# Performance work log

Hardware: AMD Instinct MI355X
Metric: run time of the kernel (lower is better)

## Reference

```python
"""Bidirectional hybrid encoder trunk: DEPTH post-norm (DeepNorm) layers, each one parallel mixer sub-layer.

Each layer runs three token mixers in parallel on the same normalised stream x (B, S, D).
  A: 2-D neighbourhood attention on a (ROWS x GRID_W) token grid with a learned 2-D relative position bias.
  B: grouped-query attention with per-head RMS-normed q/k and 2-D axial rotary (row / column), no mask.
  C: chunked gMLP spatial gating u * (W_s LN(v) + b) with a full (bidirectional) 128x128 W_s per channel group.
One combined input projection feeds all three mixers, their SiLU gate paths and the merge gates.
Each branch output is multiplied by SiLU(z_branch), projected to D_MODEL, weighted by a per-channel
sigmoid gate from the input, and the branches are summed. One output projection follows.
Residual: x <- LayerNorm(alpha * x + sublayer(x)) with alpha = (2*DEPTH)^(1/4).
Inputs: x (BATCH, SEQ, D_MODEL) float32 plus per-layer parameters stacked on a leading DEPTH axis.
Output: (BATCH, SEQ, D_MODEL).
"""
import jax, jax.numpy as jnp
from jax import lax

D_MODEL = 1024
BATCH = 8
SEQ = 2048
DEPTH = 2

GRID_W = 64
HEAD_DIM = 64
NA_HEADS = D_MODEL // 128
NA_WIDTH = NA_HEADS * HEAD_DIM
NA_KH_MAX = 8
NA_KW = 16
GQA_HEADS = D_MODEL // 128
GQA_KV_HEADS = max(1, GQA_HEADS // 4)
GQA_WIDTH = GQA_HEADS * HEAD_DIM
GQA_KV_WIDTH = GQA_KV_HEADS * HEAD_DIM
Q_BLOCK = 128
ROPE_THETA = 10000.0
ROPE_AXIS_DIM = HEAD_DIM // 2
SG_WIDTH = D_MODEL // 2
SG_GROUPS = SG_WIDTH // HEAD_DIM
SG_CHUNK = 128
N_BRANCH = 3
LN_EPS = 1e-5
RMS_EPS = 1e-6
DEEPNORM_ALPHA = (2.0 * DEPTH) ** 0.25
DEEPNORM_BETA = (8.0 * DEPTH) ** -0.25
IN_SPLITS = (NA_WIDTH, NA_WIDTH, NA_WIDTH, NA_WIDTH,
             GQA_WIDTH, GQA_KV_WIDTH, GQA_KV_WIDTH, GQA_WIDTH,
             SG_WIDTH, SG_WIDTH, SG_WIDTH,
             N_BRANCH * D_MODEL)
IN_WIDTH = 4 * NA_WIDTH + 2 * GQA_WIDTH + 2 * GQA_KV_WIDTH + 3 * SG_WIDTH + N_BRANCH * D_MODEL


def _split_points():
    pts, acc = [], 0
    for w in IN_SPLITS[:-1]:
        acc += w
        pts.append(acc)
    return pts


def layer_norm(x, g, b):
    xf = x.astype(jnp.float32)
    mu = jnp.mean(xf, axis=-1, keepdims=True)
    var = jnp.mean(jnp.square(xf - mu), axis=-1, keepdims=True)
    return ((xf - mu) * lax.rsqrt(var + LN_EPS)).astype(x.dtype) * g + b


def rms_norm(x, g):
    xf = x.astype(jnp.float32)
    ms = jnp.mean(jnp.square(xf), axis=-1, keepdims=True)
    return (xf * lax.rsqrt(ms + RMS_EPS)).astype(x.dtype) * g


def axial_rope_tables(s):
    t = jnp.arange(s)
    row = (t // GRID_W).astype(jnp.float32)
    col = (t % GRID_W).astype(jnp.float32)
    freqs = ROPE_THETA ** (-jnp.arange(0, ROPE_AXIS_DIM, 2, dtype=jnp.float32) / ROPE_AXIS_DIM)
    ang = jnp.concatenate([row[:, None] * freqs, col[:, None] * freqs], axis=-1)
    return jnp.cos(ang), jnp.sin(ang)


def apply_rope(x, cos, sin):
    xf = x.astype(jnp.float32).reshape(*x.shape[:-1], HEAD_DIM // 2, 2)
    x0, x1 = xf[..., 0], xf[..., 1]
    c = cos[None, :, None, :]
    s = sin[None, :, None, :]
    out = jnp.stack([x0 * c - x1 * s, x0 * s + x1 * c], axis=-1)
    return out.reshape(x.shape).astype(x.dtype)


def neighbourhood_attention(q, k, v, rpb):
    b, s, h, dh = q.shape
    rows = s // GRID_W
    kh = min(NA_KH_MAX, rows)
    r = jnp.arange(rows)
    row_start = jnp.clip(r - kh // 2, 0, rows - kh)
    key_rows = row_start[:, None] + jnp.arange(kh)[None, :]
    c = jnp.arange(GRID_W)
    col_start = jnp.clip(c - NA_KW // 2, 0, GRID_W - NA_KW)
    col_valid = (c[None, :] >= col_start[:, None]) & (c[None, :] < col_start[:, None] + NA_KW)
    qg = q.reshape(b, rows, GRID_W, h, dh)
    kg = k.reshape(b, rows, GRID_W, h, dh)[:, key_rows]
    vg = v.reshape(b, rows, GRID_W, h, dh)[:, key_rows]
    scores = jnp.einsum('brqhd,brjkhd->bhrqjk', qg, kg).astype(jnp.float32) * (dh ** -0.5)
    row_off = key_rows - r[:, None] + (NA_KH_MAX - 1)
    col_off = jnp.clip(c[None, :] - c[:, None] + (NA_KW - 1), 0, 2 * NA_KW - 2)
    bias = rpb[:, row_off[:, None, :, None], col_off[None, :, None, :]]
    scores = scores + bias.astype(jnp.float32)
    scores = jnp.where(col_valid[:, None, :], scores, jnp.float32(-1e30))
    shp = scores.shape
    p = jax.nn.softmax(scores.reshape(b, h, rows, GRID_W, kh * GRID_W), axis=-1)
    p = p.reshape(shp).astype(v.dtype)
    out = jnp.einsum('bhrqjk,brjkhd->brqhd', p, vg)
    return out.reshape(b, s, h * dh)


def gqa_attention(q, k, v):
    b, s, hq, dh = q.shape
    hkv = k.shape[2]
    grp = hq // hkv
    nblk = s // Q_BLOCK
    qb = q.reshape(b, nblk, Q_BLOCK, hkv, grp, dh).transpose(1, 0, 2, 3, 4, 5)
    scale = dh ** -0.5

    def block(qi):
        sc = jnp.einsum('bqkgd,bskd->bkgqs', qi, k).astype(jnp.float32) * scale
        p = jax.nn.softmax(sc, axis=-1).astype(v.dtype)
        return jnp.einsum('bkgqs,bskd->bqkgd', p, v)

    out = lax.map(block, qb)
    return out.transpose(1, 0, 2, 3, 4, 5).reshape(b, s, hq * dh)


def spatial_gating(u, v, ln_g, ln_b, w_s, b_s):
    b, s, wc = u.shape
    vn = layer_norm(v, ln_g, ln_b)
    vc = vn.reshape(b, s // SG_CHUNK, SG_CHUNK, SG_GROUPS, wc // SG_GROUPS)
    mixed = jnp.einsum('gmn,bcngd->bcmgd', w_s, vc) + b_s.T[None, None, :, :, None]
    return u * mixed.reshape(b, s, wc)


def hybrid_layer(x, w_in, b_in, na_rpb, q_norm_g, k_norm_g, sg_ln_g, sg_ln_b, sg_w, sg_b,
                 w_br_a, w_br_b, w_br_c, w_out, b_out, ln_g, ln_b, rope_cos, rope_sin):
    b, s, d = x.shape
    hcat = x @ w_in + b_in
    (na_q, na_k, na_v, na_z, gq_q, gq_k, gq_v, gq_z,
     sg_u, sg_v, sg_z, gates) = jnp.split(hcat, _split_points(), axis=-1)

    y_a = neighbourhood_attention(na_q.reshape(b, s, NA_HEADS, HEAD_DIM),
                                  na_k.reshape(b, s, NA_HEADS, HEAD_DIM),
                                  na_v.reshape(b, s, NA_HEADS, HEAD_DIM), na_rpb)
    p_a = (y_a * jax.nn.silu(na_z)) @ w_br_a

    q = apply_rope(rms_norm(gq_q.reshape(b, s, GQA_HEADS, HEAD_DIM), q_norm_g), rope_cos, rope_sin)
    k = apply_rope(rms_norm(gq_k.reshape(b, s, GQA_KV_HEADS, HEAD_DIM), k_norm_g), rope_cos, rope_sin)
    y_b = gqa_attention(q, k, gq_v.reshape(b, s, GQA_KV_HEADS, HEAD_DIM))
    p_b = (y_b * jax.nn.silu(gq_z)) @ w_br_b

    y_c = spatial_gating(sg_u, sg_v, sg_ln_g, sg_ln_b, sg_w, sg_b)
    p_c = (y_c * jax.nn.silu(sg_z)) @ w_br_c

    g = jax.nn.sigmoid(gates.reshape(b, s, N_BRANCH, d))
    merged = g[:, :, 0] * p_a + g[:, :, 1] * p_b + g[:, :, 2] * p_c
    sub = merged @ w_out + b_out
    return layer_norm(DEEPNORM_ALPHA * x + sub, ln_g, ln_b)


def setup_inputs(seed: int = 0) -> dict:
    key = jax.random.key(seed)
    ks = jax.random.split(key, 20)
    L, D = DEPTH, D_MODEL

    def nrm(k, shape, scale):
        return jax.random.normal(k, shape, jnp.float32) * scale

    return {
        "x": nrm(ks[0], (BATCH, SEQ, D), 1.0),
        "ln_in_g": 1.0 + nrm(ks[1], (D,), 0.02),
        "ln_in_b": nrm(ks[2], (D,), 0.02),
        "w_in": nrm(ks[3], (L, D, IN_WIDTH), D ** -0.5),
        "b_in": nrm(ks[4], (L, IN_WIDTH), 0.02),
        "na_rpb": nrm(ks[5], (L, NA_HEADS, 2 * NA_KH_MAX - 1, 2 * NA_KW - 1), 0.1),
        "q_norm_g": 1.0 + nrm(ks[6], (L, HEAD_DIM), 0.02),
        "k_norm_g": 1.0 + nrm(ks[7], (L, HEAD_DIM), 0.02),
        "sg_ln_g": 1.0 + nrm(ks[8], (L, SG_WIDTH), 0.02),
        "sg_ln_b": nrm(ks[9], (L, SG_WIDTH), 0.02),
        "sg_w": nrm(ks[10], (L, SG_GROUPS, SG_CHUNK, SG_CHUNK), SG_CHUNK ** -0.5),
        "sg_b": 1.0 + nrm(ks[11], (L, SG_GROUPS, SG_CHUNK), 0.02),
        "w_br_a": nrm(ks[12], (L, NA_WIDTH, D), NA_WIDTH ** -0.5),
        "w_br_b": nrm(ks[13], (L, GQA_WIDTH, D), GQA_WIDTH ** -0.5),
        "w_br_c": nrm(ks[14], (L, SG_WIDTH, D), SG_WIDTH ** -0.5),
        "w_out": nrm(ks[15], (L, D, D), (D ** -0.5) * DEEPNORM_BETA),
        "b_out": nrm(ks[16], (L, D), 0.02),
        "ln_post_g": 1.0 + nrm(ks[17], (L, D), 0.02),
        "ln_post_b": nrm(ks[18], (L, D), 0.02),
    }


def reference(x, ln_in_g, ln_in_b, w_in, b_in, na_rpb, q_norm_g, k_norm_g, sg_ln_g, sg_ln_b,
              sg_w, sg_b, w_br_a, w_br_b, w_br_c, w_out, b_out, ln_post_g, ln_post_b):
    s = x.shape[1]
    rope_cos, rope_sin = axial_rope_tables(s)
    h = layer_norm(x, ln_in_g, ln_in_b)
    for l in range(DEPTH):
        h = hybrid_layer(h, w_in[l], b_in[l], na_rpb[l], q_norm_g[l], k_norm_g[l],
                         sg_ln_g[l], sg_ln_b[l], sg_w[l], sg_b[l],
                         w_br_a[l], w_br_b[l], w_br_c[l], w_out[l], b_out[l],
                         ln_post_g[l], ln_post_b[l], rope_cos, rope_sin)
    return h
```

## Files before the change

### kernel.hip

```cpp
#include <hip/hip_runtime.h>
#include <hip/hip_cooperative_groups.h>
#include <cstdio>
#include <cstdint>
namespace cg = cooperative_groups;
namespace pg8 {
#define PG8_LAS __attribute__((address_space(3)))
typedef unsigned short bf16_t;
typedef short bf16x8 __attribute__((ext_vector_type(8)));
typedef float f32x4 __attribute__((ext_vector_type(4)));
typedef unsigned u32x4 __attribute__((ext_vector_type(4)));
constexpr int BM = 256, BK = 64, HALF = 128, HTB = HALF * BK * 2  , STAGE_BYTES = 8 * HTB, NXCD = 8, WGM = 8;

__host__ __device__ __forceinline__ int lds_byte(int r, int c) { const int st = (r >> 4) * 2 + (c >> 5), rr = r & 15, cc = c & 31, ob = rr * 64 + cc * 2; return st * 1024 + (ob ^ (((ob >> 9) & 1) << 5)); }
__host__ __device__ __forceinline__ void stage_rc(int b, int& R, int& C) { const int st = b / 1024, sb = b % 1024, swz = sb ^ (((sb >> 9) & 1) << 5); R = (st >> 1) * 16 + swz / 64; C = (st & 1) * 32 + (swz % 64) / 2; }
__host__ __device__ __forceinline__ int perm32(int rho) { const int n = rho >> 4, i = rho & 15; return 8 * (i >> 2) + 4 * n + (i & 3); }

struct Unit { int pm, pn; };
struct Gemm { const bf16_t* A; const bf16_t* Bt; int M, N, K, lda, ldb; };

struct StaticOrder {
    int nM, nN, nwg, G, c;
    __host__ __device__ void init(int M, int N, int G_, int c_) { nM = M / BM; nN = N / BM; nwg = nM * nN; G = G_; c = c_; }
    __host__ __device__ bool next(int i, Unit& u) const {
        const long L = (long)i * G + c; if (L >= nwg) return false;
// ... 518 lines not shown
constexpr size_t WS_WOUT = 38 * MiB;
constexpr size_t WS_SGW = 42 * MiB;
constexpr size_t WS_XN = 44 * MiB;
constexpr size_t WS_QU = 76 * MiB;
constexpr size_t WS_REST = 124 * MiB;
constexpr size_t WS_END = 229 * MiB;
constexpr int RING_OFF = 0;
constexpr int LDS_BYTES = 163840;
constexpr int MISC_OFF = LDS_BYTES - 64;
constexpr size_t WS_BAR = 228 * MiB;

#define GAS __attribute__((address_space(1)))
#define LAS __attribute__((address_space(3)))
typedef unsigned short bf16;
typedef unsigned v4u __attribute__((ext_vector_type(4)));
typedef unsigned v2u __attribute__((ext_vector_type(2)));
typedef float f32x4 __attribute__((ext_vector_type(4)));
typedef short bf16x8 __attribute__((ext_vector_type(8)));
#define LDS_WAIT() asm volatile("s_waitcnt lgkmcnt(0)" ::: "memory")
__device__ __forceinline__ unsigned f2bf(float f) { unsigned u = __builtin_bit_cast(unsigned, f); return (u + 0x7fffu + ((u >> 16) & 1u)) >> 16; }
__device__ __forceinline__ unsigned pk2(float lo, float hi) { return f2bf(lo) | (f2bf(hi) << 16); }
__device__ __forceinline__ float bflo(unsigned w) { return __uint_as_float(w << 16); }
__device__ __forceinline__ float bfhi(unsigned w) { return __uint_as_float(w & 0xffff0000u); }
__device__ __forceinline__ float wave_sum(float v) {
#pragma unroll
    for (int o = 1; o < 64; o <<= 1) v += __shfl_xor(v, o);
    return v;
}
__host__ __device__ __forceinline__ int v2l(int vc) {
    if (vc < 512) return vc;
    if (vc < 1024) return vc - 512 + 2048;
    if (vc < 1536) return vc - 1024 + 3328;
    if (vc < 2048) return vc - 1536 + 512;
    if (vc < 2560) return vc - 2048 + 1024;
    if (vc < 3072) return vc - 2560 + 1536;
    if (vc < 3200) return vc - 3072 + 2560;
    if (vc < 3328) return vc - 3200 + 2688;
    if (vc < 3840) return vc - 3328 + 2816;
    return vc;
}
__device__ __forceinline__ void transpose_item(const float* W, int N, int k0, int n0, bf16* WT, int ldt, int dst_row0, int kofs, LAS float* scr, int lane) {
    float tv[32];
#pragma unroll
    for (int i = 0; i < 32; ++i) tv[i] = __builtin_nontemporal_load(W + (size_t)(k0 + 2 * i + (lane >> 5)) * N + n0 + (lane & 31));
#pragma unroll
    for (int i = 0; i < 32; ++i) scr[(2 * i + (lane >> 5)) * 33 + (lane & 31)] = tv[i];
    LDS_WAIT(); asm volatile("" ::: "memory");
    const int c = lane & 7;
#pragma unroll
    for (int j = 0; j < 4; ++j) { const int n = (lane >> 3) + 8 * j; const LAS float* s = scr + (8 * c) * 33 + n;
        v4u o; o.x = pk2(s[0 * 33], s[1 * 33]); o.y = pk2(s[2 * 33], s[3 * 33]); o.z = pk2(s[4 * 33], s[5 * 33]); o.w = pk2(s[6 * 33], s[7 * 33]);
        *(GAS v4u*)(WT + (size_t)(dst_row0 + n) * ldt + kofs + k0 + 8 * c) = o; }
    LDS_WAIT(); asm volatile("" ::: "memory");
}
template <int NR> __device__ __forceinline__ void ln_rows(const float* xbase, int m0, int stride, int mmax, const float* g, const float* bta, float* obase, bf16* bbase, int lane, bool wr_en = true) {
    f32x4 v[NR][4]; float s[NR];
#pragma unroll
    for (int r = 0; r < NR; ++r) { const int m = min(m0 + r * stride, mmax - 1); const GAS f32x4* xr = (const GAS f32x4*)(xbase + (size_t)m * D) + lane; s[r] = 0.f;
#pragma unroll
        for (int j = 0; j < 4; ++j) v[r][j] = xr[64 * j]; }
#pragma unroll
    for (int r = 0; r < NR; ++r)
#pragma unroll
        for (int j = 0; j < 4; ++j) s[r] += (v[r][j].x + v[r][j].y) + (v[r][j].z + v[r][j].w);
#pragma unroll
    for (int o = 1; o < 64; o <<= 1)
#pragma unroll
        for (int r = 0; r < NR; ++r) s[r] += __shfl_xor(s[r], o);
    float s2[NR];
#pragma unroll
    for (int r = 0; r < NR; ++r) { const float mean = s[r] * (1.f / D); s2[r] = 0.f;
#pragma unroll
        for (int j = 0; j < 4; ++j) { v[r][j] = v[r][j] - mean; s2[r] += (v[r][j].x * v[r][j].x + v[r][j].y * v[r][j].y) + (v[r][j].z * v[r][j].z + v[r][j].w * v[r][j].w); } }
#pragma unroll
    for (int o = 1; o < 64; o <<= 1)
#pragma unroll
        for (int r = 0; r < NR; ++r) s2[r] += __shfl_xor(s2[r], o);
#pragma unroll
    for (int j = 0; j < 4; ++j) { const f32x4 gg = ((const GAS f32x4*)g)[lane + 64 * j], bb = ((const GAS f32x4*)bta)[lane + 64 * j];
#pragma unroll
        for (int r = 0; r < NR; ++r) { const int m = m0 + r * stride; const float rstd = 1.f / sqrtf(s2[r] * (1.f / D) + LN_EPS); const f32x4 y = v[r][j] * rstd * gg + bb;
            if (wr_en && m < mmax) { ((GAS f32x4*)(obase + (size_t)m * D) + lane)[64 * j] = y; v2u w; w.x = pk2(y.x, y.y); w.y = pk2(y.z, y.w); ((GAS v2u*)(bbase + (size_t)m * D) + lane)[64 * j] = w; } } }
}

#define RLX_AGENT __ATOMIC_RELAXED, __HIP_MEMORY_SCOPE_AGENT
#define XB_TMO      128
#define XB_XCNT(j)  (256  + 64 * (j))
#define XB_XSUB(j)  (1280 + 64 * (j))
#define XB_XGEN(j)  (2304 + 64 * (j))
#define XB_TOP      3328
#define XB_TOPGEN   3392
#define XCD_BAR_WORDS 3456
#define XB_SPIN_CAP (1u << 18)

__device__ __forceinline__ unsigned xb_ld(unsigned* p)              { return __hip_atomic_load(p, __ATOMIC_RELAXED, __HIP_MEMORY_SCOPE_AGENT); }
__device__ __forceinline__ unsigned xb_add(unsigned* p, unsigned v) { return __hip_atomic_fetch_add(p, v, __ATOMIC_RELAXED, __HIP_MEMORY_SCOPE_AGENT); }
__device__ __forceinline__ unsigned xb_xcc_id() { return (unsigned)__builtin_amdgcn_s_getreg((3 << 11) | 20) & 0xFu; }
#define XB_SPIN(cond, bar) do { unsigned _sp = 0; while (cond) { __builtin_amdgcn_s_sleep(1); \
    if ((++_sp & 255u) == 0u) { if (xb_ld(&(bar)[XB_TMO])) break; if (_sp > XB_SPIN_CAP) { atomicAdd(&(bar)[XB_TMO], 1u); break; } } } } while (0)

struct XcdBarrier {
    unsigned* bar; unsigned x;
    volatile LAS unsigned* st;
};

__device__ __forceinline__ XcdBarrier xcd_barrier_post(unsigned* bar, volatile LAS unsigned* st) {
    XcdBarrier b; b.bar = bar; b.x = xb_xcc_id(); b.st = st;
    if (threadIdx.x == 0) (void)xb_add(&bar[XB_XCNT(b.x)], 1u);
    return b;
}
__device__ __forceinline__ void xcd_barrier_complete(unsigned* bar, unsigned x, unsigned& nloc, unsigned& nx) {
    const unsigned G = gridDim.x * gridDim.y * gridDim.z;
    unsigned sum, cnt, mine, sp = 0u;
    for (;;) {
        sum = 0u; cnt = 0u; mine = 0u;
#pragma unroll
        for (unsigned j = 0; j < 16; ++j) { const unsigned c = xb_ld(&bar[XB_XCNT(j)]); sum += c; cnt += (c > 0u) ? 1u : 0u; mine = (j == x) ? c : mine; }
        if (sum == G) break;
        __builtin_amdgcn_s_sleep(1);
        if ((++sp & 255u) == 0u) { if (xb_ld(&bar[XB_TMO])) break; if (sp > XB_SPIN_CAP) { atomicAdd(&bar[XB_TMO], 1u); break; } }
    }
    nloc = mine > 0u ? mine : 1u; nx = cnt > 0u ? cnt : 1u;
}

__device__ __forceinline__ void xcd_barrier(const XcdBarrier& b) {
    asm volatile("s_waitcnt vmcnt(0)" ::: "memory");
    __syncthreads();
    if (threadIdx.x == 0) {
        unsigned* bar = b.bar;
        __builtin_amdgcn_s_waitcnt(0);
        unsigned nloc = b.st[0], nx = b.st[1];
        if (nloc == 0u) { xcd_barrier_complete(bar, b.x, nloc, nx); b.st[0] = nloc; b.st[1] = nx; }
        const unsigned old = xb_add(&bar[XB_XSUB(b.x)], 1u);
        const unsigned gen = old / nloc;
        if (old + 1u == (gen + 1u) * nloc) {
            __builtin_amdgcn_fence(__ATOMIC_RELEASE, "agent");
            asm volatile("s_waitcnt vmcnt(0)" ::: "memory");
            const unsigned og = xb_add(&bar[XB_TOP], 1u);
            const unsigned tg = og / nx;
            if (og + 1u == (tg + 1u) * nx) xb_add(&bar[XB_TOPGEN], 1u);
            else XB_SPIN(xb_ld(&bar[XB_TOPGEN]) == tg, bar);
            __builtin_amdgcn_fence(__ATOMIC_ACQUIRE, "agent");
            xb_add(&bar[XB_XGEN(b.x)], 1u);
            asm volatile("s_waitcnt vmcnt(0)" ::: "memory");
        } else {
            XB_SPIN(xb_ld(&bar[XB_XGEN(b.x)]) == gen, bar);
            __builtin_amdgcn_fence(__ATOMIC_ACQUIRE, "agent");
            asm volatile("s_waitcnt vmcnt(0)" ::: "memory");
        }
    }
    __syncthreads();
}

constexpr int NA_K = 0, NA_V = 65536, NA_MS = 131072, NA_ML = NA_MS + 4 * 16 * 68 * 4, NA_RP = NA_ML + 8 * 32 * 4, NA_END = NA_RP + 480 * 4;
static_assert(NA_END <= LDS_BYTES, "NA LDS map");
__device__ __forceinline__ void na_stage_write(LAS unsigned char* lds, int slot, int key, int dc, v4u kv, v4u vv) {
    *(LAS v4u*)(lds + NA_K + slot * 8192 + key * 128 + ((dc ^ (key & 7)) << 4)) = kv;
    LAS unsigned char* vb = lds + NA_V + slot * 8192 + (dc * 8) * 128 + (key & 7) * 2; const int kc = key >> 3;
#pragma unroll
    for (int e = 0; e < 4; ++e) {
        *(LAS unsigned short*)(vb + (2 * e) * 128 + ((kc ^ (2 * e)) << 4)) = (unsigned short)(vv[e] & 0xffffu);
        *(LAS unsigned short*)(vb + (2 * e + 1) * 128 + ((kc ^ (2 * e + 1)) << 4)) = (unsigned short)(vv[e] >> 16); }
}
__device__ __forceinline__ void na_unit(LAS unsigned char* lds, int b, int h, int oct, bf16* QU, const bf16* REST, const float* rpb, bool wr_en) {
    int tid_ = threadIdx.x; asm volatile("" : "+v"(tid_)); const int tid = tid_, lane = tid & 63, wid = __builtin_amdgcn_readfirstlane(tid >> 6), fr = lane & 15, fq = lane >> 4;
    const int qb = wid & 3, kh = wid >> 2, c0 = 16 * qb, w0 = min(max(16 * qb - 8, 0), 32);
    bf16* Qb = QU + (size_t)b * SEQ * QUP + h * 64;
    const bf16* Kb = REST + (size_t)b * SEQ * RESTP + h * 64; const bf16* Vb = Kb + 512; const bf16* Zb = Kb + 1024;
    LAS float* RP = (LAS float*)(lds + NA_RP); LAS float* ML = (LAS float*)(lds + NA_ML); LAS float* MS = (LAS float*)(lds + NA_MS);
    if (tid < 465) RP[tid] = rpb[h * 465 + tid] * LOG2E;
    const int skey = tid >> 3, sdc = tid & 7;
    int rs = min(max(8 * oct - 4, 0), 24);
#pragma unroll
    for (int half = 0; half < 2; ++half) { v4u kv[4], vv[4];
#pragma unroll
        for (int j = 0; j < 4; ++j) { const int kr = rs + half * 4 + j; const size_t off = (size_t)(kr * 64 + skey) * RESTP + sdc * 8; kv[j] = *(const v4u*)(Kb + off); vv[j] = *(const v4u*)(Vb + off); }
#pragma unroll
        for (int j = 0; j < 4; ++j) { const int kr = rs + half * 4 + j; na_stage_write(lds, kr & 7, skey, sdc, kv[j], vv[j]); } }
    __syncthreads();
    for (int i = 0; i < 8; ++i) {
        const int r = 8 * oct + i;
        const int rs_next = (i < 7) ? min(max(r + 1 - 4, 0), 24) : rs; const bool adv = rs_next > rs;
        v4u pk = (v4u){0u, 0u, 0u, 0u}, pv = pk;
        if (adv) { const size_t off = (size_t)((rs_next + 7) * 64 + skey) * RESTP + sdc * 8; pk = *(const v4u*)(Kb + off); pv = *(const v4u*)(Vb + off); }
        const bf16* qp = Qb + (size_t)(r * 64 + c0 + fr) * QUP + fq * 8;
        const bf16x8 q0 = *(const bf16x8*)qp, q1 = *(const bf16x8*)(qp + 32);
        const int c = c0 + fr, cs = min(max(c - 8, 0), 48);
        float sc[4][8]; float mx = -1e30f;
        const int keya = w0 + 8 * (fr >> 2) + (fr & 3);
#pragma unroll
        for (int jr = 0; jr < 4; ++jr) { const int kr = rs + kh * 4 + jr, slot = kr & 7;
            const LAS unsigned char* kb = lds + NA_K + slot * 8192;
            const int ka = keya, kbk = keya + 4;
            const bf16x8 a0 = *(const LAS bf16x8*)(kb + ka * 128 + ((fq ^ (ka & 7)) << 4)), a1 = *(const LAS bf16x8*)(kb + ka * 128 + (((4 + fq) ^ (ka & 7)) << 4));
            const bf16x8 b0 = *(const LAS bf16x8*)(kb + kbk * 128 + ((fq ^ (kbk & 7)) << 4)), b1 = *(const LAS bf16x8*)(kb + kbk * 128 + (((4 + fq) ^ (kbk & 7)) << 4));
            f32x4 sa = (f32x4){0.f, 0.f, 0.f, 0.f}, sb = sa;
            sa = __builtin_amdgcn_mfma_f32_16x16x32_bf16(a0, q0, sa, 0, 0, 0); sa = __builtin_amdgcn_mfma_f32_16x16x32_bf16(a1, q1, sa, 0, 0, 0);
            sb = __builtin_amdgcn_mfma_f32_16x16x32_bf16(b0, q0, sb, 0, 0, 0); sb = __builtin_amdgcn_mfma_f32_16x16x32_bf16(b1, q1, sb, 0, 0, 0);
            const LAS float* rprow = RP + (kr - r + 7) * 31 + 15 - c;
#pragma unroll
            for (int jj = 0; jj < 8; ++jj) { const int k = w0 + 8 * fq + jj; const bool ok = (k >= cs) && (k < cs + 16);
                const float s = (jj < 4 ? sa[jj] : sb[jj - 4]) + (ok ? rprow[k] : 0.f);
                sc[jr][jj] = ok ? s : -1e30f; mx = fmaxf(mx, sc[jr][jj]); } }
        mx = fmaxf(mx, __shfl_xor(mx, 16)); mx = fmaxf(mx, __shfl_xor(mx, 32));
        float ls = 0.f; bf16x8 pa[4];
#pragma unroll
        for (int jr = 0; jr < 4; ++jr) { float p[8];
#pragma unroll
            for (int jj = 0; jj < 8; ++jj) { p[jj] = __builtin_amdgcn_exp2f(sc[jr][jj] - mx); ls += p[jj]; }
            v4u w; w.x = pk2(p[0], p[1]); w.y = pk2(p[2], p[3]); w.z = pk2(p[4], p[5]); w.w = pk2(p[6], p[7]); pa[jr] = __builtin_bit_cast(bf16x8, w); }
        ls += __shfl_xor(ls, 16); ls += __shfl_xor(ls, 32);
        f32x4 o[4];
#pragma unroll
        for (int db = 0; db < 4; ++db) { o[db] = (f32x4){0.f, 0.f, 0.f, 0.f}; const int d = 16 * db + fr;
#pragma unroll
            for (int jr = 0; jr < 4; ++jr) { const int slot = (rs + kh * 4 + jr) & 7;
                const bf16x8 vb = *(const LAS bf16x8*)(lds + NA_V + slot * 8192 + d * 128 + ((((w0 >> 3) + fq) ^ (d & 7)) << 4));
                o[db] = __builtin_amdgcn_mfma_f32_16x16x32_bf16(pa[jr], vb, o[db], 0, 0, 0); } }
        if (fq == 0) { ML[wid * 32 + fr] = mx; ML[wid * 32 + 16 + fr] = ls; }
        if (kh == 1) {
#pragma unroll
            for (int db = 0; db < 4; ++db)
#pragma unroll
                for (int j = 0; j < 4; ++j) MS[(qb * 16 + 4 * fq + j) * 68 + 16 * db + fr] = o[db][j]; }
        __syncthreads();
        if (adv) na_stage_write(lds, (rs_next + 7) & 7, skey, sdc, pk, pv);
        if (kh == 0) {
#pragma unroll
            for (int j = 0; j < 4; ++j) { const int q = 4 * fq + j;
                const float m0 = ML[wid * 32 + q], l0 = ML[wid * 32 + 16 + q], m1 = ML[(wid + 4) * 32 + q], l1 = ML[(wid + 4) * 32 + 16 + q];
                const float mt = fmaxf(m0, m1), a0 = __builtin_amdgcn_exp2f(m0 - mt), a1 = __builtin_amdgcn_exp2f(m1 - mt), inv = 1.0f / (l0 * a0 + l1 * a1);
                const size_t tok = (size_t)(r * 64 + c0 + q);
#pragma unroll
                for (int db = 0; db < 4; ++db) { const int d = 16 * db + fr;
                    const float ov = (o[db][j] * a0 + MS[(qb * 16 + q) * 68 + d] * a1) * inv;
                    const float z = __uint_as_float((unsigned)Zb[tok * RESTP + d] << 16);
                    if (wr_en) Qb[tok * QUP + d] = (bf16)f2bf(ov * z); } } }
        __syncthreads();
        rs = rs_next;
    }
}

__device__ __forceinline__ void sg_unit(LAS unsigned char* lds, int b, int chunk, int gh, bf16* QU, const bf16* REST, const float* lng, const float* lnb, const bf16* sgw, const float* sgb, bool wr_en) {
    int tid_ = threadIdx.x; asm volatile("" : "+v"(tid_)); const int tid = tid_, lane = tid & 63, wid = __builtin_amdgcn_readfirstlane(tid >> 6), fr = lane & 15, fq = lane >> 4;
    const size_t tok0 = (size_t)b * SEQ + chunk * 128;
    const bf16* Vp = REST + tok0 * RESTP + 2304; const bf16* Zp = REST + tok0 * RESTP + 2816; bf16* Up = QU + tok0 * QUP + 1024;
    {
        f32x4 g0 = *(const f32x4*)(lng + lane * 8), g1 = *(const f32x4*)(lng + lane * 8 + 4), b0 = *(const f32x4*)(lnb + lane * 8), b1 = *(const f32x4*)(lnb + lane * 8 + 4);
        const bool mine = (lane >> 5) == gh; const int cl0 = (lane & 31) * 8;
        for (int i = 0; i < 16; ++i) { const int n = wid * 16 + i;
            const v4u raw = *(const v4u*)(Vp + (size_t)n * RESTP + lane * 8);
            float x[8];
#pragma unroll
            for (int e = 0; e < 4; ++e) { x[2 * e] = bflo(raw[e]); x[2 * e + 1] = bfhi(raw[e]); }
            float s = 0.f;
#pragma unroll
            for (int e = 0; e < 8; ++e) s += x[e];
            const float mean = wave_sum(s) * (1.0f / 512.0f); float s2 = 0.f;
#pragma unroll
            for (int e = 0; e < 8; ++e) { x[e] -= mean; s2 += x[e] * x[e]; }
            const float rstd = 1.f / sqrtf(wave_sum(s2) * (1.0f / 512.0f) + LN_EPS);
            if (mine) {
#pragma unroll
                for (int e = 0; e < 8; ++e) { const float y = x[e] * rstd * (e < 4 ? g0[e] : g1[e - 4]) + (e < 4 ? b0[e] : b1[e - 4]); const int cl = cl0 + e;
                    *(LAS unsigned short*)(lds + cl * 256 + (((n >> 3) ^ (cl & 15)) << 4) + (n & 7) * 2) = (unsigned short)f2bf(y); } }
        }
    }
    __syncthreads();
    {
        const int gl = wid & 3, g = 4 * gh + gl, mh = wid >> 2;
        const bf16* Wg = sgw + (size_t)g * 128 * 128;
        f32x4 acc[4][4];
#pragma unroll
        for (int db = 0; db < 4; ++db)
#pragma unroll
            for (int mb = 0; mb < 4; ++mb) acc[db][mb] = (f32x4){0.f, 0.f, 0.f, 0.f};
#pragma unroll
        for (int ks = 0; ks < 4; ++ks) { bf16x8 af[4], bfr[4];
#pragma unroll
            for (int db = 0; db < 4; ++db) { const int cl = gl * 64 + 16 * db + fr; af[db] = *(const LAS bf16x8*)(lds + cl * 256 + (((ks * 4 + fq) ^ (cl & 15)) << 4)); }
#pragma unroll
            for (int mb = 0; mb < 4; ++mb) bfr[mb] = *(const bf16x8*)(Wg + (size_t)(64 * mh + 16 * mb + fr) * 128 + ks * 32 + fq * 8);
#pragma unroll
            for (int db = 0; db < 4; ++db)
#pragma unroll
                for (int mb = 0; mb < 4; ++mb) acc[db][mb] = __builtin_amdgcn_mfma_f32_16x16x32_bf16(af[db], bfr[mb], acc[db][mb], 0, 0, 0); }
#pragma unroll
        for (int mb = 0; mb < 4; ++mb) { const int m = 64 * mh + 16 * mb + fr; const float bs = sgb[g * 128 + m];
#pragma unroll
            for (int db = 0; db < 4; ++db) { const int c = 64 * g + 16 * db + 4 * fq;
                const v2u uu = *(const v2u*)(Up + (size_t)m * QUP + c), zz = *(const v2u*)(Zp + (size_t)m * RESTP + c); const f32x4 a = acc[db][mb];
                v2u w; w.x = pk2(bflo(uu.x) * (a[0] + bs) * bflo(zz.x), bfhi(uu.x) * (a[1] + bs) * bfhi(zz.x)); w.y = pk2(bflo(uu.y) * (a[2] + bs) * bflo(zz.y), bfhi(uu.y) * (a[3] + bs) * bfhi(zz.y));
                if (wr_en) *(v2u*)(Up + (size_t)m * QUP + c) = w; } }
    }
    __syncthreads();
}
struct Args {
    const float *x, *ln_in_g, *ln_in_b, *w_in, *b_in, *na_rpb, *q_norm_g, *k_norm_g, *sg_ln_g, *sg_ln_b, *sg_w, *sg_b, *w_br_a, *w_br_b, *w_br_c, *w_out, *b_out, *ln_post_g, *ln_post_b;
    float* out; unsigned char* ws; int force; int pad;
};
#ifndef PROBE
#define PROBE 0
#endif
typedef const __attribute__((address_space(4))) Args* KArgs;
__device__ __forceinline__ KArgs kargs() { KArgs p = (KArgs)__builtin_amdgcn_kernarg_segment_ptr(); asm volatile("" : "+s"(p)); return p; }
#define WSP(off) ((unsigned char*)kargs()->ws + (off))
__global__ void __launch_bounds__(NWAVES * 64, 2) mega_fwd(Args a_unused) {
    extern __shared__ __attribute__((aligned(16))) unsigned char lds_raw[];
    cg::grid_group grid = cg::this_grid();
    LAS unsigned char* lds = (LAS unsigned char*)lds_raw;
    const int tid = threadIdx.x, lane = tid & 63, wave = __builtin_amdgcn_readfirstlane(tid >> 6);
    const int G = gridDim.x, bx = blockIdx.x; const int vcu = (G % 8 == 0) ? (bx % 8) * (G / 8) + bx / 8 : bx;
    if (tid < 16) ((LAS unsigned*)(lds + MISC_OFF))[tid] = 0u;
    if (bx == 0) { unsigned* barw = (unsigned*)WSP(WS_BAR); for (int i = tid; i < XCD_BAR_WORDS; i += NWAVES * 64) barw[i] = 0u; }
    __syncthreads();
    const int gw = vcu * NWAVES + wave, NGW = G * NWAVES;
#define BIASV ((float*)WSP(WS_BIASV))
#define WIN ((bf16*)WSP(WS_WIN))
#define WBR ((bf16*)WSP(WS_WBR))
#define WOUT ((bf16*)WSP(WS_WOUT))
#define SGW ((bf16*)WSP(WS_SGW))
#define XN ((bf16*)WSP(WS_XN))
#define QU ((bf16*)WSP(WS_QU))
#define REST ((bf16*)WSP(WS_REST))
#define GT REST
#define H (kargs()->out)

#define GRID_BAR() do { XcdBarrier b_; b_.bar = (unsigned*)WSP(WS_BAR); b_.x = xb_xcc_id(); b_.st = (volatile LAS unsigned*)(lds + MISC_OFF); xcd_barrier(b_); } while (0)
#ifndef SKIPMASK
#define SKIPMASK 0
#endif
#define SKIP(b) (SKIPMASK != 0 && pass == 0 && ((SKIPMASK) & (b)))
    { constexpr int pass = 0;
    if (!SKIP(1)) for (int rep = 0; rep < ((PROBE & 64) ? 2 : 1); ++rep) {
        LAS float* scr = (LAS float*)(lds + wave * 16384);
        constexpr int I_IN = 16 * (INW / 32), I_BR = 8 * 32, I_OUT = 16 * 32;
        constexpr int PER_L = I_IN + 3 * I_BR + I_OUT, NITEMS = DEPTH * PER_L;
        for (int it = gw; it < NITEMS; it += NGW) {
            const int l = it / PER_L; int r = it % PER_L;
            if (r < I_IN) { const int kb = r / (INW / 32), pb = r % (INW / 32);
                const int tile = pb >> 3, wblk = pb & 7, bj = wblk >> 2, wc = wblk & 3; const int vc0 = tile * 256 + wc * 64 + bj * 32;
                transpose_item(kargs()->w_in + (size_t)l * D * INW, INW, 64 * kb, v2l(vc0), WIN + (size_t)l * INW * D, D, 32 * pb, 0, scr, lane); continue; }
            r -= I_IN;
            if (r < 3 * I_BR) { const int br = r / I_BR, q = r % I_BR, kb = q / 32, nb = q % 32; const float* W = (br == 0 ? kargs()->w_br_a : br == 1 ? kargs()->w_br_b : kargs()->w_br_c) + (size_t)l * 512 * D;
                transpose_item(W, D, 64 * kb, 32 * nb, WBR + (size_t)l * D * 1536, 1536, 32 * nb, 512 * br, scr, lane); continue; }
            r -= 3 * I_BR;
            { const int kb = r / 32, nb = r % 32; transpose_item(kargs()->w_out + (size_t)l * D * D, D, 64 * kb, 32 * nb, WOUT + (size_t)l * D * D, D, 32 * nb, 0, scr, lane); }
        }
        const int gt = (vcu * NWAVES + wave) * 64 + lane, NGT = NGW * 64;
        for (int i = gt; i < DEPTH * 8 * 128 * 128 / 2; i += NGT) { const float2 v = ((const float2*)kargs()->sg_w)[i]; ((unsigned*)SGW)[i] = pk2(v.x, v.y); }
        for (int i = gt; i < DEPTH * INW; i += NGT) { const int l = i / INW, p = i % INW; BIASV[i] = kargs()->b_in[l * INW + v2l(p)]; }
        for (int m = gw; m < M; m += 4 * NGW) ln_rows<4>(kargs()->x, m, NGW, M, kargs()->ln_in_g, kargs()->ln_in_b, H, XN, lane);
    }
    if (pass > 0) GRID_BAR();
    if (pass == 0) {
    grid.sync();
    (void)xcd_barrier_post((unsigned*)WSP(WS_BAR), (volatile LAS unsigned*)(lds + MISC_OFF));
    }

    { constexpr int l = 0;
#ifndef NO_P1
        if (!SKIP(2)) for (int rep = 0; rep < ((PROBE & 16) ? 2 : 1); ++rep) {
            pg8::Gemm g{XN, WIN + (size_t)l * INW * D, M, NMIX, D, D, D}; pg8::StaticOrder S; S.init(M, NMIX, G, bx);
            pg8::EpiIn E{QU, REST, BIASV + l * INW, kargs()->q_norm_g + l * 64, kargs()->k_norm_g + l * 64};
            pg8::gemm_phase<pg8::EpiIn, pg8::StaticOrder, true, true>(lds + RING_OFF, g, S, E);
        }
#endif
        GRID_BAR();
        {
            const attn_body::AttnTensors AT{(const attn_body::bf16*)(QU + 512), (const attn_body::bf16*)(REST + 1536), (const attn_body::bf16*)(REST + 1664), (const attn_body::bf16*)(REST + 1792), (attn_body::bf16*)(QU + 512)};
#ifndef NO_ATT
            if (!SKIP(4)) for (int rep = 0; rep < ((PROBE & 8) ? 2 : 1); ++rep) { attn_body::attn_phase<8>((char*)lds_raw + RING_OFF, AT, vcu, G, (rep == ((PROBE & 8) ? 1 : 0)) || (kargs()->force != 0)); __syncthreads(); }
#endif
            __syncthreads();
#ifndef NO_NA
            if (!SKIP(8)) for (int rep = 0; rep < ((PROBE & 2) ? 2 : 1); ++rep)
            for (int U = vcu; U < BATCH * 8 * 4; U += G) na_unit(lds, U >> 5, (U >> 2) & 7, U & 3, QU, REST, kargs()->na_rpb + (size_t)l * 8 * 465, (rep == ((PROBE & 2) ? 1 : 0)) || (kargs()->force != 0));
#endif
            __syncthreads();
#ifndef NO_SG
            if (!SKIP(16)) for (int rep = 0; rep < ((PROBE & 4) ? 2 : 1); ++rep)
            for (int U = vcu; U < BATCH * 16 * 2; U += G) sg_unit(lds, U >> 5, (U >> 1) & 15, U & 1, QU, REST, kargs()->sg_ln_g + l * 512, kargs()->sg_ln_b + l * 512, SGW + (size_t)l * 8 * 128 * 128, kargs()->sg_b + l * 8 * 128, (rep == ((PROBE & 4) ? 1 : 0)) || (kargs()->force != 0));
#endif
        }
        GRID_BAR();
#ifndef NO_P1B
        if (!SKIP(32)) for (int rep = 0; rep < ((PROBE & 32) ? 2 : 1); ++rep) {
            pg8::Gemm g{XN, WIN + (size_t)l * INW * D + (size_t)NMIX * D, M, NGATE, D, D, D}; pg8::StaticOrder S; S.init(M, NGATE, G, bx);
            pg8::EpiGate E{GT, BIASV + l * INW + NMIX};
            pg8::gemm_phase<pg8::EpiGate, pg8::StaticOrder, true, true>(lds + RING_OFF, g, S, E);
        }
#endif
        GRID_BAR();
#ifndef NO_P3
        if (!SKIP(64)) for (int rep = 0; rep < ((PROBE & 32) ? 2 : 1); ++rep) {
            pg8::Gemm g{QU, WBR + (size_t)l * D * 1536, M, D, 1536, 1536, 1536}; pg8::StaticOrder S; S.init(M, D, G, bx);
            pg8::EpiMerge E{GT, XN};
            pg8::gemm_phase<pg8::EpiMerge, pg8::StaticOrder, true, true>(lds + RING_OFF, g, S, E);
        }
#endif
        GRID_BAR();
#ifndef NO_P4
        if (!SKIP(128)) for (int rep = 0; rep < ((PROBE & 128) ? 2 : 1); ++rep) {
            pg8::Gemm g{XN, WOUT + (size_t)l * D * D, M, D, D, D, D}; pg8::StaticOrder S; S.init(M, D, G, bx);
            pg8::EpiOut E{H, kargs()->b_out + l * D, ALPHA, (rep == ((PROBE & 128) ? 1 : 0)) || (kargs()->force != 0)};
            pg8::gemm_phase<pg8::EpiOut, pg8::StaticOrder, true, true>(lds + RING_OFF, g, S, E);
        }
#endif
        GRID_BAR();
        if (!SKIP(256)) for (int rep = 0; rep < ((PROBE & 256) ? 2 : 1); ++rep)
        for (int m = gw; m < M; m += 4 * NGW) ln_rows<4>(H, m, NGW, M, kargs()->ln_post_g + l * D, kargs()->ln_post_b + l * D, H, XN, lane, (rep == ((PROBE & 256) ? 1 : 0)) || (kargs()->force != 0));
        if (l + 1 < DEPTH) GRID_BAR();
        if (PROBE & 1) { for (int i = 0; i < 6; ++i) GRID_BAR(); }
    }
    { constexpr int l = 1;
#ifndef NO_P1
        if (!SKIP(2)) for (int rep = 0; rep < ((PROBE & 16) ? 2 : 1); ++rep) {
            pg8::Gemm g{XN, WIN + (size_t)l * INW * D, M, NMIX, D, D, D}; pg8::StaticOrder S; S.init(M, NMIX, G, bx);
            pg8::EpiIn E{QU, REST, BIASV + l * INW, kargs()->q_norm_g + l * 64, kargs()->k_norm_g + l * 64};
            pg8::gemm_phase<pg8::EpiIn, pg8::StaticOrder, true, true>(lds + RING_OFF, g, S, E);
        }
#endif
        GRID_BAR();
        {
            const attn_body::AttnTensors AT{(const attn_body::bf16*)(QU + 512), (const attn_body::bf16*)(REST + 1536), (const attn_body::bf16*)(REST + 1664), (const attn_body::bf16*)(REST + 1792), (attn_body::bf16*)(QU + 512)};
#ifndef NO_ATT
            if (!SKIP(4)) for (int rep = 0; rep < ((PROBE & 8) ? 2 : 1); ++rep) { attn_body::attn_phase<8>((char*)lds_raw + RING_OFF, AT, vcu, G, (rep == ((PROBE & 8) ? 1 : 0)) || (kargs()->force != 0)); __syncthreads(); }
#endif
            __syncthreads();
#ifndef NO_NA
            if (!SKIP(8)) for (int rep = 0; rep < ((PROBE & 2) ? 2 : 1); ++rep)
            for (int U = vcu; U < BATCH * 8 * 4; U += G) na_unit(lds, U >> 5, (U >> 2) & 7, U & 3, QU, REST, kargs()->na_rpb + (size_t)l * 8 * 465, (rep == ((PROBE & 2) ? 1 : 0)) || (kargs()->force != 0));
#endif
            __syncthreads();
#ifndef NO_SG
            if (!SKIP(16)) for (int rep = 0; rep < ((PROBE & 4) ? 2 : 1); ++rep)
            for (int U = vcu; U < BATCH * 16 * 2; U += G) sg_unit(lds, U >> 5, (U >> 1) & 15, U & 1, QU, REST, kargs()->sg_ln_g + l * 512, kargs()->sg_ln_b + l * 512, SGW + (size_t)l * 8 * 128 * 128, kargs()->sg_b + l * 8 * 128, (rep == ((PROBE & 4) ? 1 : 0)) || (kargs()->force != 0));
#endif
        }
        GRID_BAR();
#ifndef NO_P1B
        if (!SKIP(32)) for (int rep = 0; rep < ((PROBE & 32) ? 2 : 1); ++rep) {
            pg8::Gemm g{XN, WIN + (size_t)l * INW * D + (size_t)NMIX * D, M, NGATE, D, D, D}; pg8::StaticOrder S; S.init(M, NGATE, G, bx);
            pg8::EpiGate E{GT, BIASV + l * INW + NMIX};
            pg8::gemm_phase<pg8::EpiGate, pg8::StaticOrder, true, true>(lds + RING_OFF, g, S, E);
// ... 48 lines not shown
```

Baseline: 1.241 ms.

## Prefetch NA queries, stage NA output through LDS, batch SG layernorm loads

In the neighbourhood-attention unit, the next row's Q fragments and the current row's Z gate are fetched ahead of the compute. The output is written to an LDS tile and then stored as coalesced 16-byte vectors multiplied by Z, replacing scattered scalar bf16 loads and stores. The spatial-gating layernorm now loads all 16 rows up front and reduces four rows at once with a single-pass mean/variance. The gating epilogue hoists its U/Z loads ahead of the math. Together these aim to cut global-memory latency and uncoalesced traffic, at the cost of more registers and LDS and a slightly less accurate E[x²]−mean² variance.

```diff
diff --git a/kernel.hip b/kernel.hip
--- a/kernel.hip
+++ b/kernel.hip
@@ -694,7 +694,7 @@
     __syncthreads();
 }
 
-constexpr int NA_K = 0, NA_V = 65536, NA_MS = 131072, NA_ML = NA_MS + 4 * 16 * 68 * 4, NA_RP = NA_ML + 8 * 32 * 4, NA_END = NA_RP + 480 * 4;
+constexpr int NA_K = 0, NA_V = 65536, NA_MS = 131072, NA_ML = NA_MS + 4 * 16 * 68 * 4, NA_RP = NA_ML + 8 * 32 * 4, NA_YT = NA_RP + 480 * 4, NA_END = NA_YT + 64 * 144;
 static_assert(NA_END <= LDS_BYTES, "NA LDS map");
 __device__ __forceinline__ void na_stage_write(LAS unsigned char* lds, int slot, int key, int dc, v4u kv, v4u vv) {
     *(LAS v4u*)(lds + NA_K + slot * 8192 + key * 128 + ((dc ^ (key & 7)) << 4)) = kv;
@@ -710,6 +710,7 @@
     bf16* Qb = QU + (size_t)b * SEQ * QUP + h * 64;
     const bf16* Kb = REST + (size_t)b * SEQ * RESTP + h * 64; const bf16* Vb = Kb + 512; const bf16* Zb = Kb + 1024;
     LAS float* RP = (LAS float*)(lds + NA_RP); LAS float* ML = (LAS float*)(lds + NA_ML); LAS float* MS = (LAS float*)(lds + NA_MS);
+    LAS unsigned char* YT = lds + NA_YT;
     if (tid < 465) RP[tid] = rpb[h * 465 + tid] * LOG2E;
     const int skey = tid >> 3, sdc = tid & 7;
     int rs = min(max(8 * oct - 4, 0), 24);
@@ -719,14 +720,17 @@
         for (int j = 0; j < 4; ++j) { const int kr = rs + half * 4 + j; const size_t off = (size_t)(kr * 64 + skey) * RESTP + sdc * 8; kv[j] = *(const v4u*)(Kb + off); vv[j] = *(const v4u*)(Vb + off); }
 #pragma unroll
         for (int j = 0; j < 4; ++j) { const int kr = rs + half * 4 + j; na_stage_write(lds, kr & 7, skey, sdc, kv[j], vv[j]); } }
+    bf16x8 q0, q1;
+    { const bf16* qp = Qb + (size_t)((8 * oct) * 64 + c0 + fr) * QUP + fq * 8; q0 = *(const bf16x8*)qp; q1 = *(const bf16x8*)(qp + 32); }
     __syncthreads();
     for (int i = 0; i < 8; ++i) {
         const int r = 8 * oct + i;
         const int rs_next = (i < 7) ? min(max(r + 1 - 4, 0), 24) : rs; const bool adv = rs_next > rs;
         v4u pk = (v4u){0u, 0u, 0u, 0u}, pv = pk;
         if (adv) { const size_t off = (size_t)((rs_next + 7) * 64 + skey) * RESTP + sdc * 8; pk = *(const v4u*)(Kb + off); pv = *(const v4u*)(Vb + off); }
-        const bf16* qp = Qb + (size_t)(r * 64 + c0 + fr) * QUP + fq * 8;
-        const bf16x8 q0 = *(const bf16x8*)qp, q1 = *(const bf16x8*)(qp + 32);
+        bf16x8 nq0 = q0, nq1 = q1;
+        if (i < 7) { const bf16* qp = Qb + (size_t)((r + 1) * 64 + c0 + fr) * QUP + fq * 8; nq0 = *(const bf16x8*)qp; nq1 = *(const bf16x8*)(qp + 32); }
+        const v4u zv = *(const v4u*)(Zb + (size_t)(r * 64 + skey) * RESTP + sdc * 8);
         const int c = c0 + fr, cs = min(max(c - 8, 0), 48);
         float sc[4][8]; float mx = -1e30f;
         const int keya = w0 + 8 * (fr >> 2) + (fr & 3);
@@ -772,15 +776,18 @@
             for (int j = 0; j < 4; ++j) { const int q = 4 * fq + j;
                 const float m0 = ML[wid * 32 + q], l0 = ML[wid * 32 + 16 + q], m1 = ML[(wid + 4) * 32 + q], l1 = ML[(wid + 4) * 32 + 16 + q];
                 const float mt = fmaxf(m0, m1), a0 = __builtin_amdgcn_exp2f(m0 - mt), a1 = __builtin_amdgcn_exp2f(m1 - mt), inv = 1.0f / (l0 * a0 + l1 * a1);
-                const size_t tok = (size_t)(r * 64 + c0 + q);
 #pragma unroll
                 for (int db = 0; db < 4; ++db) { const int d = 16 * db + fr;
                     const float ov = (o[db][j] * a0 + MS[(qb * 16 + q) * 68 + d] * a1) * inv;
-                    const float z = __uint_as_float((unsigned)Zb[tok * RESTP + d] << 16);
-                    if (wr_en) Qb[tok * QUP + d] = (bf16)f2bf(ov * z); } } }
+                    *(LAS unsigned short*)(YT + (c0 + q) * 144 + d * 2) = (unsigned short)f2bf(ov); } } }
         __syncthreads();
-        rs = rs_next;
-    }
+        { const v4u yv = *(const LAS v4u*)(YT + skey * 144 + sdc * 16); v4u w;
+#pragma unroll
+            for (int e = 0; e < 4; ++e) w[e] = pk2(bflo(yv[e]) * bflo(zv[e]), bfhi(yv[e]) * bfhi(zv[e]));
+            if (wr_en) *(v4u*)(Qb + (size_t)(r * 64 + skey) * QUP + sdc * 8) = w; }
+        rs = rs_next; q0 = nq0; q1 = nq1;
+    }
+    __syncthreads();
 }
 
 __device__ __forceinline__ void sg_unit(LAS unsigned char* lds, int b, int chunk, int gh, bf16* QU, const bf16* REST, const float* lng, const float* lnb, const bf16* sgw, const float* sgb, bool wr_en) {
@@ -788,24 +795,31 @@
     const size_t tok0 = (size_t)b * SEQ + chunk * 128;
     const bf16* Vp = REST + tok0 * RESTP + 2304; const bf16* Zp = REST + tok0 * RESTP + 2816; bf16* Up = QU + tok0 * QUP + 1024;
     {
-        f32x4 g0 = *(const f32x4*)(lng + lane * 8), g1 = *(const f32x4*)(lng + lane * 8 + 4), b0 = *(const f32x4*)(lnb + lane * 8), b1 = *(const f32x4*)(lnb + lane * 8 + 4);
+        const f32x4 g0 = *(const f32x4*)(lng + lane * 8), g1 = *(const f32x4*)(lng + lane * 8 + 4), b0 = *(const f32x4*)(lnb + lane * 8), b1 = *(const f32x4*)(lnb + lane * 8 + 4);
         const bool mine = (lane >> 5) == gh; const int cl0 = (lane & 31) * 8;
-        for (int i = 0; i < 16; ++i) { const int n = wid * 16 + i;
-            const v4u raw = *(const v4u*)(Vp + (size_t)n * RESTP + lane * 8);
-            float x[8];
-#pragma unroll
-            for (int e = 0; e < 4; ++e) { x[2 * e] = bflo(raw[e]); x[2 * e + 1] = bfhi(raw[e]); }
-            float s = 0.f;
-#pragma unroll
-            for (int e = 0; e < 8; ++e) s += x[e];
-            const float mean = wave_sum(s) * (1.0f / 512.0f); float s2 = 0.f;
-#pragma unroll
-            for (int e = 0; e < 8; ++e) { x[e] -= mean; s2 += x[e] * x[e]; }
-            const float rstd = 1.f / sqrtf(wave_sum(s2) * (1.0f / 512.0f) + LN_EPS);
-            if (mine) {
-#pragma unroll
-                for (int e = 0; e < 8; ++e) { const float y = x[e] * rstd * (e < 4 ? g0[e] : g1[e - 4]) + (e < 4 ? b0[e] : b1[e - 4]); const int cl = cl0 + e;
-                    *(LAS unsigned short*)(lds + cl * 256 + (((n >> 3) ^ (cl & 15)) << 4) + (n & 7) * 2) = (unsigned short)f2bf(y); } }
+        v4u raw[16];
+#pragma unroll
+        for (int i = 0; i < 16; ++i) raw[i] = *(const v4u*)(Vp + (size_t)(wid * 16 + i) * RESTP + lane * 8);
+#pragma unroll
+        for (int bt = 0; bt < 4; ++bt) { float x[4][8], s[4], s2[4];
+#pragma unroll
+            for (int t = 0; t < 4; ++t) { s[t] = 0.f; s2[t] = 0.f;
+#pragma unroll
+                for (int e = 0; e < 4; ++e) { x[t][2 * e] = bflo(raw[4 * bt + t][e]); x[t][2 * e + 1] = bfhi(raw[4 * bt + t][e]); }
+#pragma unroll
+                for (int e = 0; e < 8; ++e) { s[t] += x[t][e]; s2[t] += x[t][e] * x[t][e]; } }
+#pragma unroll
+            for (int o = 1; o < 64; o <<= 1)
+#pragma unroll
+                for (int t = 0; t < 4; ++t) { s[t] += __shfl_xor(s[t], o); s2[t] += __shfl_xor(s2[t], o); }
+            float mean[4], rstd[4];
+#pragma unroll
+            for (int t = 0; t < 4; ++t) { mean[t] = s[t] * (1.0f / 512.0f); rstd[t] = 1.f / sqrtf(fmaxf(s2[t] * (1.0f / 512.0f) - mean[t] * mean[t], 0.f) + LN_EPS); }
+            if (mine) { const int n0 = wid * 16 + 4 * bt;
+#pragma unroll
+                for (int e = 0; e < 8; ++e) { const float ge = (e < 4 ? g0[e & 3] : g1[e & 3]), be = (e < 4 ? b0[e & 3] : b1[e & 3]); const int cl = cl0 + e;
+                    v2u w; w.x = pk2((x[0][e] - mean[0]) * rstd[0] * ge + be, (x[1][e] - mean[1]) * rstd[1] * ge + be); w.y = pk2((x[2][e] - mean[2]) * rstd[2] * ge + be, (x[3][e] - mean[3]) * rstd[3] * ge + be);
+                    *(LAS v2u*)(lds + cl * 256 + (((n0 >> 3) ^ (cl & 15)) << 4) + (n0 & 7) * 2) = w; } }
         }
     }
     __syncthreads();
@@ -829,10 +843,12 @@
                 for (int mb = 0; mb < 4; ++mb) acc[db][mb] = __builtin_amdgcn_mfma_f32_16x16x32_bf16(af[db], bfr[mb], acc[db][mb], 0, 0, 0); }
 #pragma unroll
         for (int mb = 0; mb < 4; ++mb) { const int m = 64 * mh + 16 * mb + fr; const float bs = sgb[g * 128 + m];
-#pragma unroll
-            for (int db = 0; db < 4; ++db) { const int c = 64 * g + 16 * db + 4 * fq;
-                const v2u uu = *(const v2u*)(Up + (size_t)m * QUP + c), zz = *(const v2u*)(Zp + (size_t)m * RESTP + c); const f32x4 a = acc[db][mb];
-                v2u w; w.x = pk2(bflo(uu.x) * (a[0] + bs) * bflo(zz.x), bfhi(uu.x) * (a[1] + bs) * bfhi(zz.x)); w.y = pk2(bflo(uu.y) * (a[2] + bs) * bflo(zz.y), bfhi(uu.y) * (a[3] + bs) * bfhi(zz.y));
+            v2u uu[4], zz[4];
+#pragma unroll
+            for (int db = 0; db < 4; ++db) { const int c = 64 * g + 16 * db + 4 * fq; uu[db] = *(const v2u*)(Up + (size_t)m * QUP + c); zz[db] = *(const v2u*)(Zp + (size_t)m * RESTP + c); }
+#pragma unroll
+            for (int db = 0; db < 4; ++db) { const int c = 64 * g + 16 * db + 4 * fq; const f32x4 a = acc[db][mb];
+                v2u w; w.x = pk2(bflo(uu[db].x) * (a[0] + bs) * bflo(zz[db].x), bfhi(uu[db].x) * (a[1] + bs) * bfhi(zz[db].x)); w.y = pk2(bflo(uu[db].y) * (a[2] + bs) * bflo(zz[db].y), bfhi(uu[db].y) * (a[3] + bs) * bfhi(zz[db].y));
                 if (wr_en) *(v2u*)(Up + (size_t)m * QUP + c) = w; } }
     }
     __syncthreads();
```

Result: faster. 1.180 ms (-4.9%).
